# Kernel tuning notes

Measured on AMD Instinct MI355X. Metric: run time of the kernel, lower is better.

Reference implementation:

```python
import jax, jax.numpy as jnp
from jax import lax

D_MODEL = 1024
BATCH = 1
SEQ = 16384
DEPTH = 4
DEC_BATCH = 16
DEC_SEQ = 64
PAST_LEN = 4096

CHUNK = 64
QBLOCK = 128
EPS = 1e-6
GN_EPS = 64e-5

MLA_HEADS = 8
MLA_NOPE = 64
MLA_ROPE = 32
MLA_QK = MLA_NOPE + MLA_ROPE
MLA_V = 64
MLA_WIDTH = MLA_HEADS * MLA_V
Q_RANK = 256
KV_RANK = 128
ROPE_THETA = 10000.0

RW_HEADS = 8
RW_HEAD = 64
RW_WIDTH = RW_HEADS * RW_HEAD
DECAY_LORA = 64
ICLR_LORA = 64
SHIFT_WIDTH = 3 * RW_WIDTH + DECAY_LORA + ICLR_LORA

O_CQ = Q_RANK
O_CKV = O_CQ + KV_RANK
O_KPE = O_CKV + MLA_ROPE
O_GA = O_KPE + MLA_WIDTH
O_SH = O_GA + SHIFT_WIDTH
O_GB = O_SH + RW_WIDTH
O_MA = O_GB + D_MODEL
N_IN = O_MA + D_MODEL
IN_SPLITS = (O_CQ, O_CKV, O_KPE, O_GA, O_SH, O_GB, O_MA)
SHIFT_SPLITS = (RW_WIDTH, 2 * RW_WIDTH, 3 * RW_WIDTH, 3 * RW_WIDTH + DECAY_LORA)


def _rmsnorm(x, g):
    xf = x.astype(jnp.float32)
    y = xf * lax.rsqrt(jnp.mean(xf * xf, axis=-1, keepdims=True) + EPS)
    return (y * g.astype(jnp.float32)).astype(x.dtype)


def _rope(x, pos):
    half = MLA_ROPE // 2
    inv = ROPE_THETA ** (-jnp.arange(half, dtype=jnp.float32) / half)
    ang = pos.astype(jnp.float32)[:, None] * inv[None, :]
    shape = (1, pos.shape[0]) + (1,) * (x.ndim - 3) + (half,)
    cos = jnp.cos(ang).reshape(shape)
    sin = jnp.sin(ang).reshape(shape)
    xf = x.astype(jnp.float32)
    x1, x2 = xf[..., :half], xf[..., half:]
    return jnp.concatenate([x1 * cos - x2 * sin, x2 * cos + x1 * sin], axis=-1).astype(x.dtype)


def _chunk_attention(q_nope, q_pe, k_nope, k_pe, v, q_pos, k_pos):
    B, Tq, H, _ = q_nope.shape
    scale = MLA_QK ** -0.5
    kn = k_nope.astype(jnp.float32)
    kr = k_pe.astype(jnp.float32)
    vf = v.astype(jnp.float32)
    k_chunk = k_pos // CHUNK

    def block(args):
        qn, qr, qp = args
        s = (jnp.einsum('bqhd,bkhd->bhqk', qn.astype(jnp.float32), kn)
             + jnp.einsum('bqhr,bkr->bhqk', qr.astype(jnp.float32), kr)) * scale
        allowed = k_chunk[None, :] <= (qp // CHUNK)[:, None]
        s = jnp.where(allowed[None, None], s, -jnp.inf)
        p = jax.nn.softmax(s, axis=-1)
        return jnp.einsum('bhqk,bkhd->bqhd', p, vf)

    if Tq > QBLOCK:
        nb = Tq // QBLOCK
        qn_b = jnp.moveaxis(q_nope.reshape(B, nb, QBLOCK, H, MLA_NOPE), 1, 0)
        qr_b = jnp.moveaxis(q_pe.reshape(B, nb, QBLOCK, H, MLA_ROPE), 1, 0)
        o = lax.map(block, (qn_b, qr_b, q_pos.reshape(nb, QBLOCK)))
        o = jnp.moveaxis(o, 0, 1).reshape(B, Tq, H, MLA_V)
    else:
        o = block((q_nope, q_pe, q_pos))
    return o.astype(q_nope.dtype)


def _wkv7(r, w, k, v, a, b, s0):
    def step(s, inp):
        rt, wt, kt, vt, at, bt = inp
        sa = jnp.einsum('bhvk,bhk->bhv', s, at)
        s = s * wt[:, :, None, :] + sa[..., None] * bt[:, :, None, :] + vt[..., None] * kt[:, :, None, :]
        return s, jnp.einsum('bhvk,bhk->bhv', s, rt)
    xs = (jnp.moveaxis(r, 1, 0), jnp.moveaxis(w, 1, 0), jnp.moveaxis(k, 1, 0),
          jnp.moveaxis(v, 1, 0), jnp.moveaxis(a, 1, 0), jnp.moveaxis(b, 1, 0))
    s_final, ys = lax.scan(step, s0, xs)
    return jnp.moveaxis(ys, 0, 1), s_final


def _l2norm_heads(x):
    B, T, _ = x.shape
    xh = x.reshape(B, T, RW_HEADS, RW_HEAD)
    n = jnp.sqrt(jnp.sum(xh * xh, axis=-1, keepdims=True))
    return (xh / jnp.maximum(n, 1e-12)).reshape(B, T, RW_WIDTH)


def _head_groupnorm(y, g, bias):
    B, T = y.shape[0], y.shape[1]
    mu = jnp.mean(y, axis=-1, keepdims=True)
    var = jnp.mean(jnp.square(y - mu), axis=-1, keepdims=True)
    yn = ((y - mu) * lax.rsqrt(var + GN_EPS)).reshape(B, T, RW_WIDTH)
    return yn * g.astype(jnp.float32) + bias.astype(jnp.float32)


def _mixer_layer(x, ckv_past, kpe_past, wkv0, shift0, lw):
    (norm_w, w_in, q_norm_w, kv_norm_w, w_uq, w_ukv, qn_nope, qn_rope, kn_nope, kn_rope,
     mu_shift, w0, w2, a0, a2, k_k, k_a, r_k, lnx_w, lnx_b, w_out_a, w_out_b, w_o) = lw
    B, T, _ = x.shape
    P = ckv_past.shape[1]
    dt = x.dtype
    f32 = jnp.float32
    q_pos = P + jnp.arange(T, dtype=jnp.int32)
    k_pos = jnp.arange(P + T, dtype=jnp.int32)

    h = _rmsnorm(x, norm_w)
    z = h @ w_in
    c_q, kv_lat, k_pe, gate_a, zs, gate_b, merge_a, merge_b = jnp.split(z, IN_SPLITS, axis=-1)

    q = (_rmsnorm(c_q, q_norm_w) @ w_uq).reshape(B, T, MLA_HEADS, MLA_QK)
    q_nope = _rmsnorm(q[..., :MLA_NOPE], qn_nope)
    q_pe = _rope(_rmsnorm(q[..., MLA_NOPE:], qn_rope), q_pos)
    c_kv = _rmsnorm(kv_lat, kv_norm_w)
    k_pe = _rope(_rmsnorm(k_pe, kn_rope), q_pos)
    ckv_all = jnp.concatenate([ckv_past.astype(dt), c_kv], axis=1)
    kpe_all = jnp.concatenate([kpe_past.astype(dt), k_pe], axis=1)
    kv = (ckv_all @ w_ukv).reshape(B, P + T, MLA_HEADS, MLA_NOPE + MLA_V)
    k_nope = _rmsnorm(kv[..., :MLA_NOPE], kn_nope)
    v_a = kv[..., MLA_NOPE:]
    o_a = _chunk_attention(q_nope, q_pe, k_nope, kpe_all, v_a, q_pos, k_pos)
    o_a = o_a.reshape(B, T, MLA_WIDTH) * jax.nn.silu(gate_a)

    zs_prev = jnp.concatenate([shift0.astype(dt), zs[:, :-1]], axis=1)
    zm = (zs + (zs_prev - zs) * mu_shift).astype(f32)
    r, k, v, wd, ad = jnp.split(zm, SHIFT_SPLITS, axis=-1)
    log_w = -jax.nn.softplus(-(w0 + jnp.tanh(wd) @ w2)) - 0.5
    decay = jnp.exp(-jnp.exp(log_w.astype(f32)))
    a = jax.nn.sigmoid(a0 + ad @ a2).astype(f32)
    kk = _l2norm_heads(k * k_k)
    k = k * (1.0 + (a - 1.0) * k_a)
    hs = lambda t: t.astype(f32).reshape(B, T, RW_HEADS, RW_HEAD)
    y, wkv_final = _wkv7(hs(r), hs(decay), hs(k), hs(v), hs(-kk), hs(kk * a), wkv0.astype(f32))
    y = _head_groupnorm(y, lnx_w, lnx_b)
    bonus = jnp.sum(hs(r) * hs(k) * r_k.astype(f32), axis=-1, keepdims=True) * hs(v)
    o_b = (y + bonus.reshape(B, T, RW_WIDTH)).astype(dt) * jax.nn.silu(gate_b)

    m = jax.nn.sigmoid(merge_a) * (o_a @ w_out_a) + jax.nn.sigmoid(merge_b) * (o_b @ w_out_b)
    out = x + m @ w_o
    return out, c_kv, k_pe, wkv_final.astype(dt), zs[:, -1:]


def setup_inputs(seed: int = 0) -> dict:
    key = jax.random.key(seed)
    ks = jax.random.split(key, 32)
    f = jnp.float32
    n = jax.random.normal

    def gain(k, shape):
        return 1.0 + 0.02 * n(k, shape, f)

    return {
        'x_prompt': n(ks[0], (BATCH, SEQ, D_MODEL), f),
        'x_sample': n(ks[1], (DEC_BATCH, DEC_SEQ, D_MODEL), f),
        'cache_ckv': n(ks[2], (DEPTH, DEC_BATCH, PAST_LEN, KV_RANK), f),
        'cache_kpe': n(ks[3], (DEPTH, DEC_BATCH, PAST_LEN, MLA_ROPE), f),
        'state_wkv': 0.5 * n(ks[4], (DEPTH, DEC_BATCH, RW_HEADS, RW_HEAD, RW_HEAD), f),
        'state_shift': n(ks[5], (DEPTH, DEC_BATCH, 1, SHIFT_WIDTH), f),
        'norm_w': gain(ks[6], (DEPTH, D_MODEL)),
        'w_in': n(ks[7], (DEPTH, D_MODEL, N_IN), f) * D_MODEL ** -0.5,
        'q_norm_w': gain(ks[8], (DEPTH, Q_RANK)),
        'kv_norm_w': gain(ks[9], (DEPTH, KV_RANK)),
        'w_uq': n(ks[10], (DEPTH, Q_RANK, MLA_HEADS * MLA_QK), f) * Q_RANK ** -0.5,
        'w_ukv': n(ks[11], (DEPTH, KV_RANK, MLA_HEADS * (MLA_NOPE + MLA_V)), f) * KV_RANK ** -0.5,
        'qn_nope': gain(ks[12], (DEPTH, MLA_NOPE)),
        'qn_rope': gain(ks[13], (DEPTH, MLA_ROPE)),
        'kn_nope': gain(ks[14], (DEPTH, MLA_NOPE)),
        'kn_rope': gain(ks[15], (DEPTH, MLA_ROPE)),
        'mu_shift': jax.random.uniform(ks[16], (DEPTH, SHIFT_WIDTH), f),
        'w0': jax.random.uniform(ks[17], (DEPTH, RW_WIDTH), f, -6.0, 1.0),
        'w2': 0.5 * n(ks[18], (DEPTH, DECAY_LORA, RW_WIDTH), f) * DECAY_LORA ** -0.5,
        'a0': 0.5 * n(ks[19], (DEPTH, RW_WIDTH), f),
        'a2': 0.5 * n(ks[20], (DEPTH, ICLR_LORA, RW_WIDTH), f) * ICLR_LORA ** -0.5,
        'k_k': 1.0 + 0.1 * n(ks[21], (DEPTH, RW_WIDTH), f),
        'k_a': 1.0 + 0.1 * n(ks[22], (DEPTH, RW_WIDTH), f),
        'r_k': 0.1 * n(ks[23], (DEPTH, RW_HEADS, RW_HEAD), f),
        'lnx_w': gain(ks[24], (DEPTH, RW_WIDTH)),
        'lnx_b': 0.02 * n(ks[25], (DEPTH, RW_WIDTH), f),
        'w_out_a': n(ks[26], (DEPTH, MLA_WIDTH, D_MODEL), f) * MLA_WIDTH ** -0.5,
        'w_out_b': n(ks[27], (DEPTH, RW_WIDTH, D_MODEL), f) * RW_WIDTH ** -0.5,
        'w_o': 0.5 * n(ks[28], (DEPTH, D_MODEL, D_MODEL), f) * D_MODEL ** -0.5,
    }


def reference(x_prompt, x_sample, cache_ckv, cache_kpe, state_wkv, state_shift,
              norm_w, w_in, q_norm_w, kv_norm_w, w_uq, w_ukv, qn_nope, qn_rope, kn_nope, kn_rope,
              mu_shift, w0, w2, a0, a2, k_k, k_a, r_k, lnx_w, lnx_b, w_out_a, w_out_b, w_o):
    B = x_prompt.shape[0]
    dt = x_prompt.dtype
    empty_ckv = jnp.zeros((B, 0, KV_RANK), dt)
    empty_kpe = jnp.zeros((B, 0, MLA_ROPE), dt)
    zero_wkv = jnp.zeros((B, RW_HEADS, RW_HEAD, RW_HEAD), jnp.float32)
    zero_shift = jnp.zeros((B, 1, SHIFT_WIDTH), dt)

    yp, ys = x_prompt, x_sample
    ckv_p, kpe_p, wkv_p, sh_p = [], [], [], []
    ckv_s, kpe_s, wkv_s, sh_s = [], [], [], []
    for i in range(DEPTH):
        lw = (norm_w[i], w_in[i], q_norm_w[i], kv_norm_w[i], w_uq[i], w_ukv[i], qn_nope[i], qn_rope[i],
              kn_nope[i], kn_rope[i], mu_shift[i], w0[i], w2[i], a0[i], a2[i], k_k[i], k_a[i], r_k[i],
              lnx_w[i], lnx_b[i], w_out_a[i], w_out_b[i], w_o[i])
        yp, c1, c2, c3, c4 = _mixer_layer(yp, empty_ckv, empty_kpe, zero_wkv, zero_shift, lw)
        ckv_p.append(c1); kpe_p.append(c2); wkv_p.append(c3); sh_p.append(c4)
        ys, d1, d2, d3, d4 = _mixer_layer(ys, cache_ckv[i], cache_kpe[i], state_wkv[i], state_shift[i], lw)
        ckv_s.append(d1); kpe_s.append(d2); wkv_s.append(d3); sh_s.append(d4)

    return (yp, ys,
            jnp.stack(ckv_p), jnp.stack(kpe_p), jnp.stack(wkv_p), jnp.stack(sh_p),
            jnp.stack(ckv_s), jnp.stack(kpe_s), jnp.stack(wkv_s), jnp.stack(sh_s))
```

## Files before the change

### kernel.hip

```cpp
#include <hip/hip_runtime.h>
#include <hip/hip_cooperative_groups.h>
#include <cstdio>
namespace cg = cooperative_groups;

#define DI __device__ __forceinline__
typedef unsigned short u16;
typedef __attribute__((ext_vector_type(8))) short bf16x8;
typedef __attribute__((ext_vector_type(4))) short s16x4;
typedef __attribute__((ext_vector_type(2))) __bf16 bf2_t;
typedef __attribute__((ext_vector_type(2))) float f2_t;
typedef __attribute__((ext_vector_type(16))) float f32x16;
typedef __attribute__((ext_vector_type(4))) unsigned u32x4;
typedef __attribute__((ext_vector_type(2))) unsigned u32x2;
typedef __attribute__((ext_vector_type(4))) float f32x4;
#define MFMA32(a, b, c) __builtin_amdgcn_mfma_f32_32x32x16_bf16((a), (b), (c), 0, 0, 0)

constexpr int NP = 16384;
constexpr int NSM = 1024;
constexpr int NT = NP + NSM;
constexpr int NZ = 5248;
constexpr int ZC_KV = 256, ZC_KPE = 384, ZC_GA = 512, ZC_ZS = 1024, ZC_GB = 2688, ZC_MA = 3200, ZC_MB = 4224;
constexpr float EPS = 1e-6f;
constexpr float GN_EPS = 64e-5f;
constexpr int SHW = 1664;

constexpr size_t OFF_CKV_P = 17825792;
constexpr size_t OFF_KPE_P = 26214400;
constexpr size_t OFF_WKV_P = 28311552;
constexpr size_t OFF_SH_P = 28442624;
constexpr size_t OFF_CKV_S = 28449280;
constexpr size_t OFF_KPE_S = 28973568;
constexpr size_t OFF_WKV_S = 29104640;
constexpr size_t OFF_SH_S = 31201792;

constexpr size_t WL_STRIDE = 15728640;
constexpr size_t W_IN = 0, W_UQ = 10747904, W_UKV = 11141120, W_W2 = 11403264, W_A2 = 11468800, W_OA = 11534336, W_OB = 12582912, W_O = 13631488;
constexpr size_t WS_H = 62914560;
constexpr size_t WS_Z = WS_H + 35651584;
constexpr size_t WS_Q = WS_Z + 182714368;
constexpr size_t WS_CKVB = WS_Q + 26738688;
constexpr size_t WS_KPEB = WS_CKVB + 4456448;
constexpr size_t WS_KN = WS_KPEB + 1114112;
constexpr size_t WS_VT = WS_KN + 16777216;
constexpr size_t WS_WKVIN = WS_VT + 16777216;
constexpr size_t WS_OA = WS_WKVIN + 106954752;
constexpr size_t WS_Y = WS_OA + 17825792;
constexpr size_t WS_CTR = WS_Y + 35651584;
constexpr size_t WS_BAR = WS_CTR + 16384;
constexpr size_t WS_SH0 = WS_BAR + 16384;
constexpr size_t WS_TOTAL = WS_SH0 + 65536;
static_assert(WS_TOTAL < 536870912, "ws");

constexpr int SMEM_BYTES = 39424 + 128 * 136 * 2;

struct Params {
  const float *x_prompt, *x_sample, *cache_ckv, *cache_kpe, *state_wkv, *state_shift;
  const float *norm_w, *w_in, *q_norm_w, *kv_norm_w, *w_uq, *w_ukv, *qn_nope, *qn_rope, *kn_nope, *kn_rope;
  const float *mu_shift, *w0, *w2, *a0, *a2, *k_k, *k_a, *r_k, *lnx_w, *lnx_b, *w_out_a, *w_out_b, *w_o;
  float* out;
  char* ws;
};

__device__ const float ROPE_INV[16] = {1.0f, 0.5623413324356079f, 0.3162277638912201f, 0.17782793939113617f, 0.10000000149011612f, 0.05623413249850273f, 0.03162277489900589f, 0.017782794311642647f, 0.009999999776482582f, 0.005623413249850273f, 0.003162277629598975f, 0.0017782794311642647f, 0.0010000000474974513f, 0.000562341301701963f, 0.0003162277571391314f, 0.00017782794020604342f};

DI int tidx() { int t = threadIdx.x; asm volatile("" : "+v"(t)); return t; }
DI float bf2f(u16 h) { return __uint_as_float(((unsigned)h) << 16); }
DI unsigned pk2(float a, float b) { f2_t v = {a, b}; bf2_t r = __builtin_convertvector(v, bf2_t); return __builtin_bit_cast(unsigned, r); }
DI u16 f2bf(float a) { return (u16)(pk2(a, 0.f) & 0xffffu); }
DI float lo2f(unsigned u) { return __uint_as_float(u << 16); }
DI float hi2f(unsigned u) { return __uint_as_float(u & 0xffff0000u); }
DI float wave_sum(float v) {
  v += __builtin_bit_cast(float, __builtin_amdgcn_update_dpp(0, __builtin_bit_cast(int, v), 0x128, 0xF, 0xF, false));
  v += __builtin_bit_cast(float, __builtin_amdgcn_update_dpp(0, __builtin_bit_cast(int, v), 0x124, 0xF, 0xF, false));
  v += __builtin_bit_cast(float, __builtin_amdgcn_update_dpp(0, __builtin_bit_cast(int, v), 0x122, 0xF, 0xF, false));
  v += __builtin_bit_cast(float, __builtin_amdgcn_update_dpp(0, __builtin_bit_cast(int, v), 0x121, 0xF, 0xF, false));
  const int iv = __builtin_bit_cast(int, v);
  const float s0 = __builtin_bit_cast(float, __builtin_amdgcn_readlane(iv, 0)), s1 = __builtin_bit_cast(float, __builtin_amdgcn_readlane(iv, 16));
  const float s2 = __builtin_bit_cast(float, __builtin_amdgcn_readlane(iv, 32)), s3 = __builtin_bit_cast(float, __builtin_amdgcn_readlane(iv, 48));
  return (s0 + s1) + (s2 + s3);
}
DI float xor32(float v) { return __shfl_xor(v, 32); }
DI int crow(int reg, int h) { return (reg & 3) + 8 * (reg >> 2) + 4 * h; }
DI float sigmoidf_(float x) { return 1.f / (1.f + __expf(-x)); }
DI float siluf_(float x) { return x / (1.f + __expf(-x)); }
DI void rope_sincos(int pos, int i, float& s, float& c) {
  float ang = (float)pos * ROPE_INV[i];
  double rev = (double)ang * 0.15915494309189533577;
  double fr = rev - rint(rev);
  float f = (float)fr;
  s = __builtin_amdgcn_sinf(f);
  c = __builtin_amdgcn_cosf(f);
}
DI const float* xrow(const Params& p, int layer, int t) {
  if (layer == 0) return (t < NP) ? p.x_prompt + (size_t)t * 1024 : p.x_sample + (size_t)(t - NP) * 1024;
  return p.out + (size_t)t * 1024;
}
DI int tok_pos(int t) { return (t < NP) ? t : 4096 + ((t - NP) & 63); }

DI void conv_tile(const float* __restrict__ src, int N, u16* __restrict__ dst, int K, int k0, int n0, int kind, float* sm) {
  const int tid = tidx();
  const int nl = tid & 63, kb = tid >> 6;
  const int np_ = n0 + nl;
  int sc = np_;
  if (kind == 1) sc = (np_ < 416) ? np_ : ((np_ < 512) ? -1 : np_ - 96);
#pragma unroll
  for (int i = 0; i < 16; ++i) {
    const int kl = kb + 4 * i;
    float v = 0.f;
    if (sc >= 0) v = src[(size_t)(k0 + kl) * N + sc];
    sm[kl * 65 + nl] = v;
  }
  __syncthreads();
  const int nr = tid >> 2, kc = (tid & 3) * 16;
  unsigned o[8];
#pragma unroll
  for (int j = 0; j < 8; ++j) o[j] = pk2(sm[(kc + 2 * j) * 65 + nr], sm[(kc + 2 * j + 1) * 65 + nr]);
  uint4* d = (uint4*)(dst + (size_t)(n0 + nr) * K + k0 + kc);
  d[0] = make_uint4(o[0], o[1], o[2], o[3]);
  d[1] = make_uint4(o[4], o[5], o[6], o[7]);
  __syncthreads();
}

DI void phase_convert(const Params& p, char* smem) {
  float* sm = (float*)smem;
  for (int it = blockIdx.x; it < 4 * 1920; it += gridDim.x) {
    const int layer = it / 1920;
    int r = it % 1920;
    const float* src; u16* dst; int K, N, kind = 0, nt;
    char* wl = p.ws + (size_t)layer * WL_STRIDE;
    if (r < 1312) { src = p.w_in + (size_t)layer * 1024 * 5152; dst = (u16*)(wl + W_IN); K = 1024; N = 5152; kind = 1; nt = 82; }
    else if (r < 1360) { r -= 1312; src = p.w_uq + (size_t)layer * 256 * 768; dst = (u16*)(wl + W_UQ); K = 256; N = 768; nt = 12; }
    else if (r < 1392) { r -= 1360; src = p.w_ukv + (size_t)layer * 128 * 1024; dst = (u16*)(wl + W_UKV); K = 128; N = 1024; nt = 16; }
    else if (r < 1400) { r -= 1392; src = p.w2 + (size_t)layer * 64 * 512; dst = (u16*)(wl + W_W2); K = 64; N = 512; nt = 8; }
    else if (r < 1408) { r -= 1400; src = p.a2 + (size_t)layer * 64 * 512; dst = (u16*)(wl + W_A2); K = 64; N = 512; nt = 8; }
    else if (r < 1536) { r -= 1408; src = p.w_out_a + (size_t)layer * 512 * 1024; dst = (u16*)(wl + W_OA); K = 512; N = 1024; nt = 16; }
    else if (r < 1664) { r -= 1536; src = p.w_out_b + (size_t)layer * 512 * 1024; dst = (u16*)(wl + W_OB); K = 512; N = 1024; nt = 16; }
    else { r -= 1664; src = p.w_o + (size_t)layer * 1024 * 1024; dst = (u16*)(wl + W_O); K = 1024; N = 1024; nt = 16; }
    const int kt = r / nt, ntile = r % nt;
    conv_tile(src, N, dst, K, kt * 64, ntile * 64, kind, sm);
  }
}

DI void phase_rmsnorm(const Params& p, int layer) {
  const int wave = tidx() >> 6, lane = tidx() & 63;
  u16* H = (u16*)(p.ws + WS_H);
  const float* g = p.norm_w + layer * 1024;
  if (blockIdx.x == gridDim.x - 1) {
    u16* sh0 = (u16*)(p.ws + WS_SH0);
    for (int i = tidx(); i < 17 * SHW; i += 256) {
      const int r = i / SHW, c = i - r * SHW;
      sh0[i] = (r == 0) ? (u16)0 : f2bf(p.state_shift[((size_t)layer * 16 + (r - 1)) * SHW + c]);
    }
  }
  for (int t = blockIdx.x * 4 + wave; t < NT; t += gridDim.x * 4) {
    const float* xr = xrow(p, layer, t);
    float4 v[4];
    float ss = 0.f;
#pragma unroll
    for (int i = 0; i < 4; ++i) {
      v[i] = *(const float4*)(xr + i * 256 + lane * 4);
      ss += v[i].x * v[i].x + v[i].y * v[i].y + v[i].z * v[i].z + v[i].w * v[i].w;
    }
    ss = wave_sum(ss);
    const float rinv = rsqrtf(ss * (1.f / 1024.f) + EPS);
#pragma unroll
    for (int i = 0; i < 4; ++i) {
      const float4 g4 = *(const float4*)(g + i * 256 + lane * 4);
      uint2 o;
      o.x = pk2(v[i].x * rinv * g4.x, v[i].y * rinv * g4.y);
      o.y = pk2(v[i].z * rinv * g4.z, v[i].w * rinv * g4.w);
      *(uint2*)(H + (size_t)t * 1024 + i * 256 + lane * 4) = o;
    }
  }
}

DI void gemm_mainloop(const u16* __restrict__ R, int ldr, const u16* __restrict__ C, int ldc, int K, char* smem, f32x16 (&acc)[2][2]) {
  const int tid = tidx(), lane = tid & 63, w = tid >> 6, wr = w >> 1, wc = w & 1;
  const int l31 = lane & 31, h = lane >> 5;
  const int lrow = tid >> 3, lkc = (tid & 7) * 8;
  u32x4 rr[4], rc[4];
  const int nk = K >> 6;
#pragma unroll
  for (int i = 0; i < 4; ++i) {
    rr[i] = *(const u32x4*)(R + (size_t)(lrow + 32 * i) * ldr + lkc);
    rc[i] = *(const u32x4*)(C + (size_t)(lrow + 32 * i) * ldc + lkc);
  }
  __syncthreads();
  {
    u16* sR = (u16*)smem;
    u16* sC = sR + 128 * 72;
#pragma unroll
    for (int i = 0; i < 4; ++i) {
      *(u32x4*)(sR + (lrow + 32 * i) * 72 + lkc) = rr[i];
      *(u32x4*)(sC + (lrow + 32 * i) * 72 + lkc) = rc[i];
    }
  }
  if (nk > 1) {
#pragma unroll
    for (int i = 0; i < 4; ++i) {
      rr[i] = *(const u32x4*)(R + (size_t)(lrow + 32 * i) * ldr + 64 + lkc);
      rc[i] = *(const u32x4*)(C + (size_t)(lrow + 32 * i) * ldc + 64 + lkc);
    }
  }
  __syncthreads();
  for (int kt = 0; kt < nk; ++kt) {
    const u16* sR = (const u16*)smem + (kt & 1) * (2 * 128 * 72);
    const u16* sC = sR + 128 * 72;
    if (kt + 1 < nk) {
      u16* nR = (u16*)smem + ((kt + 1) & 1) * (2 * 128 * 72);
      u16* nC = nR + 128 * 72;
#pragma unroll
      for (int i = 0; i < 4; ++i) {
        *(u32x4*)(nR + (lrow + 32 * i) * 72 + lkc) = rr[i];
        *(u32x4*)(nC + (lrow + 32 * i) * 72 + lkc) = rc[i];
      }
    }
    if (kt + 2 < nk) {
      const int k0 = (kt + 2) * 64;
#pragma unroll
      for (int i = 0; i < 4; ++i) {
        rr[i] = *(const u32x4*)(R + (size_t)(lrow + 32 * i) * ldr + k0 + lkc);
        rc[i] = *(const u32x4*)(C + (size_t)(lrow + 32 * i) * ldc + k0 + lkc);
      }
    }
#pragma unroll
    for (int ks = 0; ks < 4; ++ks) {
      bf16x8 a[2], b[2];
#pragma unroll
      for (int mi = 0; mi < 2; ++mi) a[mi] = *(const bf16x8*)(sR + (wr * 64 + mi * 32 + l31) * 72 + ks * 16 + h * 8);
#pragma unroll
      for (int ni = 0; ni < 2; ++ni) b[ni] = *(const bf16x8*)(sC + (wc * 64 + ni * 32 + l31) * 72 + ks * 16 + h * 8);
#pragma unroll
      for (int mi = 0; mi < 2; ++mi)
#pragma unroll
        for (int ni = 0; ni < 2; ++ni) acc[mi][ni] = MFMA32(a[mi], b[ni], acc[mi][ni]);
    }
    __syncthreads();
  }
}
DI void zero_acc(f32x16 (&acc)[2][2]) {
#pragma unroll
  for (int mi = 0; mi < 2; ++mi)
#pragma unroll
    for (int ni = 0; ni < 2; ++ni)
#pragma unroll
      for (int r = 0; r < 16; ++r) acc[mi][ni][r] = 0.f;
}
DI void acc_to_lds(const f32x16 (&acc)[2][2], char* smem) {
  float* sT = (float*)smem;
  const int lane = tidx() & 63, w = tidx() >> 6;
  const int l31 = lane & 31, h = lane >> 5, wr = w >> 1, wc = w & 1;
  __syncthreads();
#pragma unroll
  for (int mi = 0; mi < 2; ++mi)
#pragma unroll
    for (int ni = 0; ni < 2; ++ni)
#pragma unroll
      for (int reg = 0; reg < 16; ++reg) sT[(wr * 64 + mi * 32 + crow(reg, h)) * 132 + wc * 64 + ni * 32 + l31] = acc[mi][ni][reg];
  __syncthreads();
}
#define EPI_ROWS(...)                                                          \
  {                                                                            \
    const float* sT_ = (const float*)smem;                                     \
    _Pragma("unroll 2") for (int it_ = 0; it_ < 16; ++it_) {                   \
      const int row = it_ * 8 + (tidx() >> 5), col = (tidx() & 31) * 4; \
      const f32x4 v = *(const f32x4*)(sT_ + row * 132 + col);                  \
      __VA_ARGS__                                                              \
    }                                                                          \
  }

DI void gemm64_mainloop(const u16* __restrict__ R, int ldr, const u16* __restrict__ C, int ldc, int K, char* smem, f32x16& acc) {
  const int tid = tidx(), lane = tid & 63, w = tid >> 6, wr = w >> 1, wc = w & 1;
  const int l31 = lane & 31, h = lane >> 5;
  const int lrow = tid >> 3, lkc = (tid & 7) * 8;
  u32x4 rr[2][2], rc[2][2];
  const int nk = K >> 6;
#define G64_GLOAD(SET, KT)                                                                    \
  {                                                                                           \
    const int k0_ = (KT) * 64;                                                                \
    _Pragma("unroll") for (int i = 0; i < 2; ++i) {                                           \
      rr[SET][i] = *(const u32x4*)(R + (size_t)(lrow + 32 * i) * ldr + k0_ + lkc);            \
      rc[SET][i] = *(const u32x4*)(C + (size_t)(lrow + 32 * i) * ldc + k0_ + lkc);            \
    }                                                                                         \
  }
#define G64_LSTORE(SET, BUF)                                                                  \
  {                                                                                           \
    u16* nR_ = (u16*)smem + (BUF) * (2 * 64 * 72);                                            \
    u16* nC_ = nR_ + 64 * 72;                                                                 \
    _Pragma("unroll") for (int i = 0; i < 2; ++i) {                                           \
      *(u32x4*)(nR_ + (lrow + 32 * i) * 72 + lkc) = rr[SET][i];                               \
      *(u32x4*)(nC_ + (lrow + 32 * i) * 72 + lkc) = rc[SET][i];                               \
    }                                                                                         \
  }
  G64_GLOAD(0, 0)
  G64_GLOAD(1, 1)
  __syncthreads();
  G64_LSTORE(0, 0)
  G64_GLOAD(0, 2)
  __syncthreads();
  for (int kt0 = 0; kt0 < nk; kt0 += 2) {
#pragma unroll
    for (int u = 0; u < 2; ++u) {
      const int kt = kt0 + u;
      const u16* sR = (const u16*)smem + u * (2 * 64 * 72);
      const u16* sC = sR + 64 * 72;
      if (kt + 1 < nk) G64_LSTORE(1 - u, 1 - u)
// ... 273 lines not shown
  float ssq = 0.f;
  const u16* WT = (const u16*)(p.ws + (size_t)layer * WL_STRIDE + W_UQ);
  u16* Q = (u16*)(p.ws + WS_Q);
  f32x16 acc[3];
#pragma unroll
  for (int m = 0; m < 3; ++m)
#pragma unroll
    for (int r = 0; r < 16; ++r) acc[m][r] = 0.f;
#pragma unroll 4
  for (int ks = 0; ks < 16; ++ks) {
    const bf16x8 bfr = normed_frag(zq + ks * 16 + h * 8, gq + ks * 16 + h * 8, ssq);
#pragma unroll
    for (int m = 0; m < 3; ++m) {
      const bf16x8 afr = *(const bf16x8*)(WT + (size_t)(hd * 96 + m * 32 + l31) * 256 + ks * 16 + h * 8);
      acc[m] = MFMA32(afr, bfr, acc[m]);
    }
  }
  {
    ssq += xor32(ssq);
    const float rinv = rsqrtf(ssq * (1.f / 256.f) + EPS);
#pragma unroll
    for (int m = 0; m < 3; ++m)
#pragma unroll
      for (int r = 0; r < 16; ++r) acc[m][r] *= rinv;
  }
  const float qs = 0.10206207261596577f * 1.4426950408889634f;
  float ss = 0.f;
#pragma unroll
  for (int m = 0; m < 2; ++m)
#pragma unroll
    for (int r = 0; r < 16; ++r) ss += acc[m][r] * acc[m][r];
  ss += xor32(ss);
  const float rn = rsqrtf(ss * (1.f / 64.f) + EPS) * qs;
  u16* qd = Q + (size_t)tok * 768 + hd * 96;
#pragma unroll
  for (int m = 0; m < 2; ++m)
#pragma unroll
    for (int q = 0; q < 4; ++q) {
      const int f0 = m * 32 + 8 * q + 4 * h;
      const float4 g = *(const float4*)(p.qn_nope + layer * 64 + f0);
      *(uint2*)(qd + f0) = make_uint2(pk2(acc[m][4 * q] * rn * g.x, acc[m][4 * q + 1] * rn * g.y), pk2(acc[m][4 * q + 2] * rn * g.z, acc[m][4 * q + 3] * rn * g.w));
    }
  float sr = 0.f;
#pragma unroll
  for (int r = 0; r < 16; ++r) sr += acc[2][r] * acc[2][r];
  sr += xor32(sr);
  const float rr = rsqrtf(sr * (1.f / 32.f) + EPS);
  const int pos = tok_pos(tok);
  float o1[8], o2[8];
#pragma unroll
  for (int r = 0; r < 8; ++r) {
    const int i = crow(r, h);
    const float x1 = acc[2][r] * rr * p.qn_rope[layer * 32 + i];
    const float x2 = acc[2][r + 8] * rr * p.qn_rope[layer * 32 + i + 16];
    float s, c;
    rope_sincos(pos, i, s, c);
    o1[r] = (x1 * c - x2 * s) * qs;
    o2[r] = (x2 * c + x1 * s) * qs;
  }
#pragma unroll
  for (int q = 0; q < 2; ++q) {
    const int i0 = 8 * q + 4 * h;
    *(uint2*)(qd + 64 + i0) = make_uint2(pk2(o1[4 * q], o1[4 * q + 1]), pk2(o1[4 * q + 2], o1[4 * q + 3]));
    *(uint2*)(qd + 64 + 16 + i0) = make_uint2(pk2(o2[4 * q], o2[4 * q + 1]), pk2(o2[4 * q + 2], o2[4 * q + 3]));
  }
}

DI void kvproj_item(const Params& p, int layer, int tt, int hd, int lane) {
  const int l31 = lane & 31, h = lane >> 5;
  const int tok = tt * 32 + l31;
  const u16* zk = (const u16*)(p.ws + WS_Z) + (size_t)tok * NZ + ZC_KV;
  const float* gk = p.kv_norm_w + layer * 128;
  float ssq = 0.f;
  const u16* WT = (const u16*)(p.ws + (size_t)layer * WL_STRIDE + W_UKV);
  u16* KN = (u16*)(p.ws + WS_KN);
  u16* VT = (u16*)(p.ws + WS_VT);
  f32x16 acc[4];
#pragma unroll
  for (int m = 0; m < 4; ++m)
#pragma unroll
    for (int r = 0; r < 16; ++r) acc[m][r] = 0.f;
#pragma unroll 4
  for (int ks = 0; ks < 8; ++ks) {
    const bf16x8 bfr = normed_frag(zk + ks * 16 + h * 8, gk + ks * 16 + h * 8, ssq);
#pragma unroll
    for (int m = 0; m < 4; ++m) {
      const bf16x8 afr = *(const bf16x8*)(WT + (size_t)(hd * 128 + m * 32 + l31) * 128 + ks * 16 + h * 8);
      acc[m] = MFMA32(afr, bfr, acc[m]);
    }
  }
  {
    ssq += xor32(ssq);
    const float rinv = rsqrtf(ssq * (1.f / 128.f) + EPS);
#pragma unroll
    for (int m = 0; m < 4; ++m)
#pragma unroll
      for (int r = 0; r < 16; ++r) acc[m][r] *= rinv;
  }
  float ss = 0.f;
#pragma unroll
  for (int m = 0; m < 2; ++m)
#pragma unroll
    for (int r = 0; r < 16; ++r) ss += acc[m][r] * acc[m][r];
  ss += xor32(ss);
  const float rn = rsqrtf(ss * (1.f / 64.f) + EPS);
  u16* kd = KN + ((size_t)hd * NP + tok) * 64;
#pragma unroll
  for (int m = 0; m < 2; ++m)
#pragma unroll
    for (int q = 0; q < 4; ++q) {
      const int f0 = m * 32 + 8 * q + 4 * h;
      const float4 g = *(const float4*)(p.kn_nope + layer * 64 + f0);
      *(uint2*)(kd + f0) = make_uint2(pk2(acc[m][4 * q] * rn * g.x, acc[m][4 * q + 1] * rn * g.y), pk2(acc[m][4 * q + 2] * rn * g.z, acc[m][4 * q + 3] * rn * g.w));
    }
#pragma unroll
  for (int m = 0; m < 2; ++m)
#pragma unroll
    for (int r = 0; r < 16; ++r) {
      const int d = m * 32 + crow(r, h);
      VT[((size_t)hd * 64 + d) * NP + tok] = f2bf(acc[2 + m][r]);
    }
}

DI void phase_proj(const Params& p, int layer) {
  const int wave = tidx() >> 6, lane = tidx() & 63;
  const int nw = gridDim.x * 4, gw = blockIdx.x * 4 + wave;
  for (int it = gw; it < 544 * 8 + 512 * 8; it += nw) {
    if (it < 544 * 8) qproj_item(p, layer, it >> 3, it & 7, lane);
    else { const int j = it - 544 * 8; kvproj_item(p, layer, j >> 3, j & 7, lane); }
  }
}

DI float wave_max(float v) {
#pragma unroll
  for (int o = 32; o > 0; o >>= 1) v = fmaxf(v, __shfl_xor(v, o));
  return v;
}
DI float attn_bound(const Params& p, int layer, int lane) {
  const float gqn = wave_max(fabsf(p.qn_nope[layer * 64 + lane])), gkn = wave_max(fabsf(p.kn_nope[layer * 64 + lane]));
  const float gqr = wave_max(fabsf(p.qn_rope[layer * 32 + (lane & 31)])), gkr = wave_max(fabsf(p.kn_rope[layer * 32 + (lane & 31)]));
  const float qs = 0.10206207261596577f * 1.4426950408889634f;
  return 1.02f * qs * (64.f * gqn * gkn + 32.f * gqr * gkr) + 0.25f;
}
template <int NSUB>
DI void attn_tile(const bf16x8 (&qf)[6], const u16* sK, const u16* sVT, int ksub0, f32x16 (&o)[2], float& l, float negB, int l31, int h) {
  f32x16 s[NSUB];
  {
    bf16x8 kf[NSUB][6];
#pragma unroll
    for (int i = 0; i < NSUB; ++i)
#pragma unroll
      for (int ks = 0; ks < 6; ++ks) kf[i][ks] = *(const bf16x8*)(sK + ((ksub0 + i) * 32 + l31) * 104 + ks * 16 + h * 8);
#pragma unroll
    for (int i = 0; i < NSUB; ++i)
#pragma unroll
      for (int r = 0; r < 16; ++r) s[i][r] = negB;
    __builtin_amdgcn_s_setprio(1);
#pragma unroll
    for (int i = 0; i < NSUB; ++i)
#pragma unroll
      for (int ks = 0; ks < 6; ++ks) s[i] = MFMA32(kf[i][ks], qf[ks], s[i]);
    __builtin_amdgcn_s_setprio(0);
    __builtin_amdgcn_sched_group_barrier(0x100, 6 * NSUB, 0);
    __builtin_amdgcn_sched_group_barrier(0x008, 6 * NSUB, 0);
  }
  bf16x8 vf[NSUB][2][2];
#pragma unroll
  for (int i = 0; i < NSUB; ++i)
#pragma unroll
    for (int st = 0; st < 2; ++st)
#pragma unroll
      for (int md = 0; md < 2; ++md) {
        const u16* vp = sVT + (md * 32 + l31) * 68 + (ksub0 + i) * 32 + 16 * st + 4 * h;
        const s16x4 lo = *(const s16x4*)vp;
        const s16x4 hi = *(const s16x4*)(vp + 8);
        vf[i][st][md] = __builtin_shufflevector(lo, hi, 0, 1, 2, 3, 4, 5, 6, 7);
      }
  float ps = 0.f;
#pragma unroll
  for (int i = 0; i < NSUB; ++i)
#pragma unroll
    for (int r = 0; r < 16; ++r) {
      const float pv = __builtin_amdgcn_exp2f(s[i][r]);
      ps += pv;
      s[i][r] = pv;
    }
  l += ps;
#pragma unroll
  for (int i = 0; i < NSUB; ++i)
#pragma unroll
    for (int st = 0; st < 2; ++st) {
      u32x4 pu;
      pu.x = pk2(s[i][8 * st + 0], s[i][8 * st + 1]);
      pu.y = pk2(s[i][8 * st + 2], s[i][8 * st + 3]);
      pu.z = pk2(s[i][8 * st + 4], s[i][8 * st + 5]);
      pu.w = pk2(s[i][8 * st + 6], s[i][8 * st + 7]);
      const bf16x8 pf = __builtin_bit_cast(bf16x8, pu);
      __builtin_amdgcn_s_setprio(1);
#pragma unroll
      for (int md = 0; md < 2; ++md) o[md] = MFMA32(vf[i][st][md], pf, o[md]);
      __builtin_amdgcn_s_setprio(0);
    }
}

DI void attn_store(const Params& p, int tok, int hd, const f32x16 (&o)[2], float linv, int h) {
  const u16* gz = (const u16*)(p.ws + WS_Z) + (size_t)tok * NZ + ZC_GA + hd * 64;
  u16* OA = (u16*)(p.ws + WS_OA) + (size_t)tok * 512 + hd * 64;
#pragma unroll
  for (int md = 0; md < 2; ++md)
#pragma unroll
    for (int q = 0; q < 4; ++q) {
      const int d0 = md * 32 + 8 * q + 4 * h;
      const uint2 g = *(const uint2*)(gz + d0);
      const float v0 = o[md][4 * q] * linv * siluf_(lo2f(g.x));
      const float v1 = o[md][4 * q + 1] * linv * siluf_(hi2f(g.x));
      const float v2 = o[md][4 * q + 2] * linv * siluf_(lo2f(g.y));
      const float v3 = o[md][4 * q + 3] * linv * siluf_(hi2f(g.y));
      *(uint2*)(OA + d0) = make_uint2(pk2(v0, v1), pk2(v2, v3));
    }
}

DI void attn_prompt_item(const Params& p, int layer, int qt, int hd, char* smem) {
  u16* sK = (u16*)smem;
  u16* sVT = (u16*)(smem + 13312);
  const int tid = tidx(), lane = tid & 63, w = tid >> 6, l31 = lane & 31, h = lane >> 5;
  const int tok = qt * 128 + w * 32 + l31;
  const u16* Q = (const u16*)(p.ws + WS_Q);
  const u16* KN = (const u16*)(p.ws + WS_KN) + (size_t)hd * NP * 64;
  const u16* KPEB = (const u16*)(p.ws + WS_KPEB);
  const u16* VT = (const u16*)(p.ws + WS_VT) + (size_t)hd * 64 * NP;
  bf16x8 qf[6];
#pragma unroll
  for (int ks = 0; ks < 6; ++ks) qf[ks] = *(const bf16x8*)(Q + (size_t)tok * 768 + hd * 96 + ks * 16 + h * 8);
  f32x16 o[2];
#pragma unroll
  for (int d = 0; d < 2; ++d)
#pragma unroll
    for (int r = 0; r < 16; ++r) o[d][r] = 0.f;
  float l = 0.f;
  const float negB = -attn_bound(p, layer, lane);
  const int nkt = 2 * qt + 2;
  const int my_nkt = (w < 2) ? nkt - 1 : nkt;
  u32x4 pk[2][2], pr[2], pv[2][2];
#define PA_GLOAD(SET, KT)                                                                        \
  {                                                                                              \
    const int key0_ = (KT) * 64;                                                                 \
    _Pragma("unroll") for (int i = 0; i < 2; ++i) {                                              \
      const int c = tid + 256 * i;                                                               \
      pk[SET][i] = *(const u32x4*)(KN + (size_t)(key0_ + (c >> 3)) * 64 + (c & 7) * 8);          \
      pv[SET][i] = *(const u32x4*)(VT + (size_t)(c >> 3) * NP + key0_ + (c & 7) * 8);            \
    }                                                                                            \
    pr[SET] = *(const u32x4*)(KPEB + (size_t)(key0_ + (tid >> 2)) * 32 + (tid & 3) * 8);         \
  }
  PA_GLOAD(0, 0)
  PA_GLOAD(1, 1)
  for (int kt0 = 0; kt0 < nkt; kt0 += 2) {
#pragma unroll
    for (int u = 0; u < 2; ++u) {
      const int kt = kt0 + u;
      __syncthreads();
#pragma unroll
      for (int i = 0; i < 2; ++i) {
        const int c = tid + 256 * i;
        *(u32x4*)(sK + (c >> 3) * 104 + (c & 7) * 8) = pk[u][i];
        u32x2* vd = (u32x2*)(sVT + (c >> 3) * 68 + (c & 7) * 8);
        vd[0] = u32x2{pv[u][i].x, pv[u][i].y};
        vd[1] = u32x2{pv[u][i].z, pv[u][i].w};
      }
      *(u32x4*)(sK + (tid >> 2) * 104 + 64 + (tid & 3) * 8) = pr[u];
      __syncthreads();
      if (kt + 2 < nkt) PA_GLOAD(u, kt + 2)
      if (kt < my_nkt) attn_tile<2>(qf, sK, sVT, 0, o, l, negB, l31, h);
    }
  }
#undef PA_GLOAD
  l += xor32(l);
  attn_store(p, tok, hd, o, 1.f / l, h);
}

DI void attn_sample_item(const Params& p, int layer, int b, int hd, char* smem) {
  u16* sC = (u16*)smem;
  u16* sK = (u16*)(smem + 17408);
  u16* sVT = (u16*)(smem + 17408 + 13312);
  u16* sW = (u16*)(smem + 39424);
  const int tid = tidx(), lane = tid & 63, w = tid >> 6, l31 = lane & 31, h = lane >> 5;
  const int khu = w & 1, part = w >> 1;
  const int qh = w >> 1, kh = w & 1;
  const int tok = NP + b * 64 + qh * 32 + l31;
  const u16* Q = (const u16*)(p.ws + WS_Q);
  const u16* WT = (const u16*)(p.ws + (size_t)layer * WL_STRIDE + W_UKV) + (size_t)hd * 128 * 128;
  __syncthreads();
#pragma unroll
  for (int i = 0; i < 8; ++i) {
    const int c = tid + 256 * i;
    *(u32x4*)(sW + (c >> 4) * 136 + (c & 15) * 8) = *(const u32x4*)(WT + (size_t)c * 8);
  }
  bf16x8 qf[6];
#pragma unroll
  for (int ks = 0; ks < 6; ++ks) qf[ks] = *(const bf16x8*)(Q + (size_t)tok * 768 + hd * 96 + ks * 16 + h * 8);
  f32x16 o[2];
#pragma unroll
  for (int d = 0; d < 2; ++d)
#pragma unroll
    for (int r = 0; r < 16; ++r) o[d][r] = 0.f;
  float l = 0.f;
  const float negB = -attn_bound(p, layer, lane);
  const float* cck = p.cache_ckv + ((size_t)layer * 16 + b) * 4096 * 128;
  const float* ckp = p.cache_kpe + ((size_t)layer * 16 + b) * 4096 * 32;
  const float* nck = p.out + OFF_CKV_S + ((size_t)layer * 16 + b) * 64 * 128;
  const float* nkp = p.out + OFF_KPE_S + ((size_t)layer * 16 + b) * 64 * 32;
  f32x4 pc[8], pp[2];
#define SA_GLOAD(KT)                                                                      \
  {                                                                                       \
    const float* s1_ = ((KT) < 64) ? cck + (size_t)(KT) * 64 * 128 : nck;                 \
    const float* s2_ = ((KT) < 64) ? ckp + (size_t)(KT) * 64 * 32 : nkp;                  \
    _Pragma("unroll") for (int i = 0; i < 8; ++i) pc[i] = *(const f32x4*)(s1_ + (size_t)(tid + 256 * i) * 4); \
    _Pragma("unroll") for (int i = 0; i < 2; ++i) pp[i] = *(const f32x4*)(s2_ + (size_t)(tid + 256 * i) * 4); \
  }
  SA_GLOAD(0)
  for (int kt = 0; kt < 65; ++kt) {
    __syncthreads();
#pragma unroll
    for (int i = 0; i < 8; ++i) {
      const int c = tid + 256 * i;
      *(u32x2*)(sC + (c >> 5) * 136 + (c & 31) * 4) = u32x2{pk2(pc[i].x, pc[i].y), pk2(pc[i].z, pc[i].w)};
    }
#pragma unroll
    for (int i = 0; i < 2; ++i) {
      const int c = tid + 256 * i;
      *(u32x2*)(sK + (c >> 3) * 104 + 64 + (c & 7) * 4) = u32x2{pk2(pp[i].x, pp[i].y), pk2(pp[i].z, pp[i].w)};
    }
    __syncthreads();
    if (kt + 1 < 65) SA_GLOAD(kt + 1)
    {
      f32x16 acc[2];
#pragma unroll
      for (int mt = 0; mt < 2; ++mt)
#pragma unroll
        for (int r = 0; r < 16; ++r) acc[mt][r] = 0.f;
      bf16x8 cfa[8];
#pragma unroll
      for (int ks = 0; ks < 8; ++ks) cfa[ks] = *(const bf16x8*)(sC + (khu * 32 + l31) * 136 + ks * 16 + h * 8);
#pragma unroll
      for (int mt = 0; mt < 2; ++mt) {
        bf16x8 wfa[8];
#pragma unroll
        for (int ks = 0; ks < 8; ++ks) wfa[ks] = *(const bf16x8*)(sW + (part * 64 + mt * 32 + l31) * 136 + ks * 16 + h * 8);
#pragma unroll
        for (int ks = 0; ks < 8; ++ks) acc[mt] = MFMA32(wfa[ks], cfa[ks], acc[mt]);
      }
      if (part == 0) {
        float ss = 0.f;
#pragma unroll
        for (int mt = 0; mt < 2; ++mt)
#pragma unroll
          for (int r = 0; r < 16; ++r) ss += acc[mt][r] * acc[mt][r];
        ss += xor32(ss);
        const float rn = rsqrtf(ss * (1.f / 64.f) + EPS);
#pragma unroll
        for (int mt = 0; mt < 2; ++mt)
#pragma unroll
          for (int q = 0; q < 4; ++q) {
            const int f0 = mt * 32 + 8 * q + 4 * h;
            const float4 g = *(const float4*)(p.kn_nope + layer * 64 + f0);
            *(u32x2*)(sK + (khu * 32 + l31) * 104 + f0) = u32x2{pk2(acc[mt][4 * q] * rn * g.x, acc[mt][4 * q + 1] * rn * g.y), pk2(acc[mt][4 * q + 2] * rn * g.z, acc[mt][4 * q + 3] * rn * g.w)};
          }
      } else {
#pragma unroll
        for (int mt = 0; mt < 2; ++mt)
#pragma unroll
          for (int r = 0; r < 16; ++r) sVT[(mt * 32 + crow(r, h)) * 68 + khu * 32 + l31] = f2bf(acc[mt][r]);
      }
    }
    __syncthreads();
    attn_tile<1>(qf, sK, sVT, kh, o, l, negB, l31, h);
  }
#undef SA_GLOAD
  __syncthreads();
  float* cb = (float*)smem;
  if (kh == 1) {
    float* d = cb + (qh * 64 + lane) * 34;
#pragma unroll
    for (int r = 0; r < 16; ++r) { d[r] = o[0][r]; d[16 + r] = o[1][r]; }
    d[32] = l;
  }
  __syncthreads();
  if (kh == 0) {
    const float* d = cb + (qh * 64 + lane) * 34;
#pragma unroll
    for (int r = 0; r < 16; ++r) { o[0][r] += d[r]; o[1][r] += d[16 + r]; }
    l += d[32];
    l += xor32(l);
    attn_store(p, tok, hd, o, 1.f / l, h);
  }
}

template <int N> DI void fmac_bc(float& acc, float srcvec, float other) {
  asm("v_fmac_f32_dpp %0, %1, %2 row_newbcast:%3 row_mask:0xf bank_mask:0xf" : "+v"(acc) : "v"(srcvec), "v"(other), "n"(N));
}
template <int N> DI float mul_bc(float srcvec, float other) {
  float r;
  asm("v_mul_f32_dpp %0, %1, %2 row_newbcast:%3 row_mask:0xf bank_mask:0xf" : "=v"(r) : "v"(srcvec), "v"(other), "n"(N));
  return r;
}
struct RplRaw { u32x2 r, e, k, a, b; unsigned v; };
template <int MODE> DI void rpl_load(RplRaw& q, const u16* s, int n, int lane) {
  q.e = *(const u32x2*)(s + 64 + 4 * n);
  q.a = *(const u32x2*)(s + 256 + 4 * n);
  q.b = *(const u32x2*)(s + 320 + 4 * n);
  if (MODE >= 1) { q.k = *(const u32x2*)(s + 128 + 4 * n); q.v = s[192 + lane]; }
  if (MODE == 2) q.r = *(const u32x2*)(s + 4 * n);
}
template <int MODE>
DI void rpl_item(const Params& p, int hd, int tok0, int nsteps, const float* Sinit, float* Sout, float* Yg, int lane) {
  const int n = lane & 15;
  float S[64];
  if (MODE == 0) {
#pragma unroll
    for (int k = 0; k < 64; ++k) S[k] = (k == lane) ? 1.f : 0.f;
  } else if (MODE == 1) {
#pragma unroll
    for (int k = 0; k < 64; ++k) S[k] = 0.f;
  } else {
#pragma unroll
    for (int k = 0; k < 64; k += 4) {
      const f32x4 t = *(const f32x4*)(Sinit + (size_t)lane * 64 + k);
      S[k] = t.x; S[k + 1] = t.y; S[k + 2] = t.z; S[k + 3] = t.w;
    }
  }
  const u16* src = (const u16*)(p.ws + WS_WKVIN) + ((size_t)hd * NT + tok0) * 384;
  RplRaw c0, c1, c2;
  rpl_load<MODE>(c0, src, n, lane);
  rpl_load<MODE>(c1, src + 384, n, lane);
  for (int t = 0; t < nsteps; ++t) {
    if (t + 2 < nsteps) rpl_load<MODE>(c2, src + (size_t)(t + 2) * 384, n, lane);
    float A0 = -lo2f(c0.a.x), A1 = -hi2f(c0.a.x), A2 = -lo2f(c0.a.y), A3 = -hi2f(c0.a.y);
    float W0 = __expf(-lo2f(c0.e.x)), W1 = __expf(-hi2f(c0.e.x)), W2 = __expf(-lo2f(c0.e.y)), W3 = __expf(-hi2f(c0.e.y));
    float B0 = lo2f(c0.b.x), B1 = hi2f(c0.b.x), B2 = lo2f(c0.b.y), B3 = hi2f(c0.b.y);
    float K0 = 0.f, K1 = 0.f, K2 = 0.f, K3 = 0.f, R0 = 0.f, R1 = 0.f, R2 = 0.f, R3 = 0.f, vv = 0.f;
    if (MODE >= 1) { K0 = lo2f(c0.k.x); K1 = hi2f(c0.k.x); K2 = lo2f(c0.k.y); K3 = hi2f(c0.k.y); vv = lo2f(c0.v); }
    if (MODE == 2) { R0 = lo2f(c0.r.x); R1 = hi2f(c0.r.x); R2 = lo2f(c0.r.y); R3 = hi2f(c0.r.y); }
    asm volatile("s_nop 1" : "+v"(A0), "+v"(A1), "+v"(A2), "+v"(A3), "+v"(W0), "+v"(W1), "+v"(W2), "+v"(W3), "+v"(B0), "+v"(B1), "+v"(B2), "+v"(B3));
    asm volatile("s_nop 1" : "+v"(K0), "+v"(K1), "+v"(K2), "+v"(K3), "+v"(R0), "+v"(R1), "+v"(R2), "+v"(R3));
    float sa0 = 0.f, sa1 = 0.f, sa2 = 0.f, sa3 = 0.f;
    fmac_bc<0>(sa0, A0, S[0]);
    fmac_bc<0>(sa1, A1, S[1]);
    fmac_bc<0>(sa2, A2, S[2]);
    fmac_bc<0>(sa3, A3, S[3]);
    fmac_bc<1>(sa0, A0, S[4]);
    fmac_bc<1>(sa1, A1, S[5]);
    fmac_bc<1>(sa2, A2, S[6]);
    fmac_bc<1>(sa3, A3, S[7]);
    fmac_bc<2>(sa0, A0, S[8]);
    fmac_bc<2>(sa1, A1, S[9]);
    fmac_bc<2>(sa2, A2, S[10]);
    fmac_bc<2>(sa3, A3, S[11]);
    fmac_bc<3>(sa0, A0, S[12]);
    fmac_bc<3>(sa1, A1, S[13]);
    fmac_bc<3>(sa2, A2, S[14]);
    fmac_bc<3>(sa3, A3, S[15]);
    fmac_bc<4>(sa0, A0, S[16]);
    fmac_bc<4>(sa1, A1, S[17]);
    fmac_bc<4>(sa2, A2, S[18]);
    fmac_bc<4>(sa3, A3, S[19]);
    fmac_bc<5>(sa0, A0, S[20]);
    fmac_bc<5>(sa1, A1, S[21]);
    fmac_bc<5>(sa2, A2, S[22]);
    fmac_bc<5>(sa3, A3, S[23]);
    fmac_bc<6>(sa0, A0, S[24]);
    fmac_bc<6>(sa1, A1, S[25]);
    fmac_bc<6>(sa2, A2, S[26]);
    fmac_bc<6>(sa3, A3, S[27]);
    fmac_bc<7>(sa0, A0, S[28]);
    fmac_bc<7>(sa1, A1, S[29]);
    fmac_bc<7>(sa2, A2, S[30]);
    fmac_bc<7>(sa3, A3, S[31]);
    fmac_bc<8>(sa0, A0, S[32]);
    fmac_bc<8>(sa1, A1, S[33]);
    fmac_bc<8>(sa2, A2, S[34]);
    fmac_bc<8>(sa3, A3, S[35]);
    fmac_bc<9>(sa0, A0, S[36]);
    fmac_bc<9>(sa1, A1, S[37]);
    fmac_bc<9>(sa2, A2, S[38]);
    fmac_bc<9>(sa3, A3, S[39]);
    fmac_bc<10>(sa0, A0, S[40]);
    fmac_bc<10>(sa1, A1, S[41]);
    fmac_bc<10>(sa2, A2, S[42]);
    fmac_bc<10>(sa3, A3, S[43]);
    fmac_bc<11>(sa0, A0, S[44]);
    fmac_bc<11>(sa1, A1, S[45]);
    fmac_bc<11>(sa2, A2, S[46]);
    fmac_bc<11>(sa3, A3, S[47]);
    fmac_bc<12>(sa0, A0, S[48]);
    fmac_bc<12>(sa1, A1, S[49]);
    fmac_bc<12>(sa2, A2, S[50]);
    fmac_bc<12>(sa3, A3, S[51]);
    fmac_bc<13>(sa0, A0, S[52]);
    fmac_bc<13>(sa1, A1, S[53]);
    fmac_bc<13>(sa2, A2, S[54]);
    fmac_bc<13>(sa3, A3, S[55]);
    fmac_bc<14>(sa0, A0, S[56]);
    fmac_bc<14>(sa1, A1, S[57]);
    fmac_bc<14>(sa2, A2, S[58]);
    fmac_bc<14>(sa3, A3, S[59]);
    fmac_bc<15>(sa0, A0, S[60]);
    fmac_bc<15>(sa1, A1, S[61]);
    fmac_bc<15>(sa2, A2, S[62]);
    fmac_bc<15>(sa3, A3, S[63]);
    const float sa = (sa0 + sa1) + (sa2 + sa3);
    float y0 = 0.f, y1 = 0.f, y2 = 0.f, y3 = 0.f;
    S[0] = mul_bc<0>(W0, S[0]);
    S[1] = mul_bc<0>(W1, S[1]);
    S[2] = mul_bc<0>(W2, S[2]);
    S[3] = mul_bc<0>(W3, S[3]);
    S[4] = mul_bc<1>(W0, S[4]);
    S[5] = mul_bc<1>(W1, S[5]);
    S[6] = mul_bc<1>(W2, S[6]);
    S[7] = mul_bc<1>(W3, S[7]);
    if (MODE >= 1) {
      fmac_bc<0>(S[0], K0, vv);
      fmac_bc<0>(S[1], K1, vv);
      fmac_bc<0>(S[2], K2, vv);
      fmac_bc<0>(S[3], K3, vv);
      fmac_bc<1>(S[4], K0, vv);
// ... 668 lines not shown
```

Before: 6.738 ms.

## Pre-convert kv cache to bf16 and vectorize decode attention smem stores

Adds a grid-wide pass in the rmsnorm phase that converts the per-layer fp32 compressed-kv and rope-key caches to bf16 in workspace. Decode attention then loads half-width bf16 tiles, and the new-token tiles come from existing bf16 buffers, so it no longer reads fp32 and repacks on the fly. The V-transpose path swaps MFMA operands so it can write packed 8-byte stores instead of scalar transposed stores, and the setprio hints in the attention tile are removed. The trade is an extra read of the fp32 cache plus a bf16 write and reread, in exchange for halved bytes inside the attention loop.

```diff
diff --git a/kernel.hip b/kernel.hip
--- a/kernel.hip
+++ b/kernel.hip
@@ -48,7 +48,9 @@
 constexpr size_t WS_CTR = WS_Y + 35651584;
 constexpr size_t WS_BAR = WS_CTR + 16384;
 constexpr size_t WS_SH0 = WS_BAR + 16384;
-constexpr size_t WS_TOTAL = WS_SH0 + 65536;
+constexpr size_t WS_CKB = WS_SH0 + 65536;
+constexpr size_t WS_KPB = WS_CKB + 16777216;
+constexpr size_t WS_TOTAL = WS_KPB + 4194304;
 static_assert(WS_TOTAL < 536870912, "ws");
 
 constexpr int SMEM_BYTES = 39424 + 128 * 136 * 2;
@@ -152,6 +154,19 @@
       sh0[i] = (r == 0) ? (u16)0 : f2bf(p.state_shift[((size_t)layer * 16 + (r - 1)) * SHW + c]);
     }
   }
+  {
+    const float* c1 = p.cache_ckv + (size_t)layer * 16 * 4096 * 128;
+    const float* c2 = p.cache_kpe + (size_t)layer * 16 * 4096 * 32;
+    u16* d1 = (u16*)(p.ws + WS_CKB);
+    u16* d2 = (u16*)(p.ws + WS_KPB);
+    constexpr int N1 = 16 * 4096 * 128 / 8, N2 = 16 * 4096 * 32 / 8;
+    for (int i = blockIdx.x * 256 + tidx(); i < N1 + N2; i += gridDim.x * 256) {
+      const float* sp = (i < N1) ? c1 + (size_t)i * 8 : c2 + (size_t)(i - N1) * 8;
+      u16* dp = (i < N1) ? d1 + (size_t)i * 8 : d2 + (size_t)(i - N1) * 8;
+      const f32x4 a = *(const f32x4*)sp, b = *(const f32x4*)(sp + 4);
+      *(u32x4*)dp = u32x4{pk2(a.x, a.y), pk2(a.z, a.w), pk2(b.x, b.y), pk2(b.z, b.w)};
+    }
+  }
   for (int t = blockIdx.x * 4 + wave; t < NT; t += gridDim.x * 4) {
     const float* xr = xrow(p, layer, t);
     float4 v[4];
@@ -731,15 +746,12 @@
 #pragma unroll
       for (int ks = 0; ks < 6; ++ks) kf[i][ks] = *(const bf16x8*)(sK + ((ksub0 + i) * 32 + l31) * 104 + ks * 16 + h * 8);
 #pragma unroll
-    for (int i = 0; i < NSUB; ++i)
+    for (int i = 0; i < NSUB; ++i) {
 #pragma unroll
       for (int r = 0; r < 16; ++r) s[i][r] = negB;
-    __builtin_amdgcn_s_setprio(1);
-#pragma unroll
-    for (int i = 0; i < NSUB; ++i)
 #pragma unroll
       for (int ks = 0; ks < 6; ++ks) s[i] = MFMA32(kf[i][ks], qf[ks], s[i]);
-    __builtin_amdgcn_s_setprio(0);
+    }
     __builtin_amdgcn_sched_group_barrier(0x100, 6 * NSUB, 0);
     __builtin_amdgcn_sched_group_barrier(0x008, 6 * NSUB, 0);
   }
@@ -775,10 +787,8 @@
       pu.z = pk2(s[i][8 * st + 4], s[i][8 * st + 5]);
       pu.w = pk2(s[i][8 * st + 6], s[i][8 * st + 7]);
       const bf16x8 pf = __builtin_bit_cast(bf16x8, pu);
-      __builtin_amdgcn_s_setprio(1);
 #pragma unroll
       for (int md = 0; md < 2; ++md) o[md] = MFMA32(vf[i][st][md], pf, o[md]);
-      __builtin_amdgcn_s_setprio(0);
     }
 }
 
@@ -884,31 +894,27 @@
     for (int r = 0; r < 16; ++r) o[d][r] = 0.f;
   float l = 0.f;
   const float negB = -attn_bound(p, layer, lane);
-  const float* cck = p.cache_ckv + ((size_t)layer * 16 + b) * 4096 * 128;
-  const float* ckp = p.cache_kpe + ((size_t)layer * 16 + b) * 4096 * 32;
-  const float* nck = p.out + OFF_CKV_S + ((size_t)layer * 16 + b) * 64 * 128;
-  const float* nkp = p.out + OFF_KPE_S + ((size_t)layer * 16 + b) * 64 * 32;
-  f32x4 pc[8], pp[2];
+  const u16* cck = (const u16*)(p.ws + WS_CKB) + (size_t)b * 4096 * 128;
+  const u16* ckp = (const u16*)(p.ws + WS_KPB) + (size_t)b * 4096 * 32;
+  const u16* nck = (const u16*)(p.ws + WS_CKVB) + (size_t)(NP + b * 64) * 128;
+  const u16* nkp = (const u16*)(p.ws + WS_KPEB) + (size_t)(NP + b * 64) * 32;
+  u32x4 pc[4], pp;
 #define SA_GLOAD(KT)                                                                      \
   {                                                                                       \
-    const float* s1_ = ((KT) < 64) ? cck + (size_t)(KT) * 64 * 128 : nck;                 \
-    const float* s2_ = ((KT) < 64) ? ckp + (size_t)(KT) * 64 * 32 : nkp;                  \
-    _Pragma("unroll") for (int i = 0; i < 8; ++i) pc[i] = *(const f32x4*)(s1_ + (size_t)(tid + 256 * i) * 4); \
-    _Pragma("unroll") for (int i = 0; i < 2; ++i) pp[i] = *(const f32x4*)(s2_ + (size_t)(tid + 256 * i) * 4); \
+    const u16* s1_ = ((KT) < 64) ? cck + (size_t)(KT) * 64 * 128 : nck;                   \
+    const u16* s2_ = ((KT) < 64) ? ckp + (size_t)(KT) * 64 * 32 : nkp;                    \
+    _Pragma("unroll") for (int i = 0; i < 4; ++i) pc[i] = *(const u32x4*)(s1_ + (size_t)(tid + 256 * i) * 8); \
+    pp = *(const u32x4*)(s2_ + (size_t)tid * 8);                                          \
   }
   SA_GLOAD(0)
   for (int kt = 0; kt < 65; ++kt) {
     __syncthreads();
 #pragma unroll
-    for (int i = 0; i < 8; ++i) {
+    for (int i = 0; i < 4; ++i) {
       const int c = tid + 256 * i;
-      *(u32x2*)(sC + (c >> 5) * 136 + (c & 31) * 4) = u32x2{pk2(pc[i].x, pc[i].y), pk2(pc[i].z, pc[i].w)};
-    }
-#pragma unroll
-    for (int i = 0; i < 2; ++i) {
-      const int c = tid + 256 * i;
-      *(u32x2*)(sK + (c >> 3) * 104 + 64 + (c & 7) * 4) = u32x2{pk2(pp[i].x, pp[i].y), pk2(pp[i].z, pp[i].w)};
-    }
+      *(u32x4*)(sC + (c >> 4) * 136 + (c & 15) * 8) = pc[i];
+    }
+    *(u32x4*)(sK + (tid >> 2) * 104 + 64 + (tid & 3) * 8) = pp;
     __syncthreads();
     if (kt + 1 < 65) SA_GLOAD(kt + 1)
     {
@@ -926,7 +932,10 @@
 #pragma unroll
         for (int ks = 0; ks < 8; ++ks) wfa[ks] = *(const bf16x8*)(sW + (part * 64 + mt * 32 + l31) * 136 + ks * 16 + h * 8);
 #pragma unroll
-        for (int ks = 0; ks < 8; ++ks) acc[mt] = MFMA32(wfa[ks], cfa[ks], acc[mt]);
+        for (int ks = 0; ks < 8; ++ks) {
+          if (part == 0) acc[mt] = MFMA32(wfa[ks], cfa[ks], acc[mt]);
+          else acc[mt] = MFMA32(cfa[ks], wfa[ks], acc[mt]);
+        }
       }
       if (part == 0) {
         float ss = 0.f;
@@ -948,7 +957,9 @@
 #pragma unroll
         for (int mt = 0; mt < 2; ++mt)
 #pragma unroll
-          for (int r = 0; r < 16; ++r) sVT[(mt * 32 + crow(r, h)) * 68 + khu * 32 + l31] = f2bf(acc[mt][r]);
+          for (int q = 0; q < 4; ++q)
+            *(u32x2*)(sVT + (mt * 32 + l31) * 68 + khu * 32 + 8 * q + 4 * h) =
+                u32x2{pk2(acc[mt][4 * q], acc[mt][4 * q + 1]), pk2(acc[mt][4 * q + 2], acc[mt][4 * q + 3])};
       }
     }
     __syncthreads();
```

Result: no change. 6.672 ms (-1.0%).
